# Kernel tuning notes

Measured on AMD Instinct MI355X. Metric: run time of the kernel, lower is better.

## Reference

```python
import jax
import jax.numpy as jnp
from jax import lax

D_MODEL = 1024
BATCH = 8
SEQ = 4096
DEPTH = 4

GRID_W = 64
CTX_LEN = 256
N_EVEN = (DEPTH + 1) // 2
N_ODD = DEPTH // 2
D_FF = 4 * D_MODEL
N_MOD = 6
EPS = 1e-6

ML_DK = 128
ML_DV = 128
ML_HEADS = D_MODEL // (2 * ML_DV)
ML_QK = ML_HEADS * ML_DK
ML_W = ML_HEADS * ML_DV
ML_CHUNK = 128
GATE_CAP = 15.0

AT_DH = 64
AT_HEADS = D_MODEL // (2 * AT_DH)
AT_KV_HEADS = AT_HEADS // 4
AT_GROUP = AT_HEADS // AT_KV_HEADS
AT_W = AT_HEADS * AT_DH
AT_KV_W = AT_KV_HEADS * AT_DH
WINDOW = 128
AT_BLOCK = 128
ROPE_BASE = 10000.0

EV_SIZES = (ML_QK, ML_QK, ML_W, ML_W, 4 * ML_HEADS, AT_W, AT_KV_W, AT_KV_W)
P_EVEN = 2 * ML_QK + 2 * ML_W + 4 * ML_HEADS + AT_W + 2 * AT_KV_W
MIX_W = ML_W + AT_W

RW_HEAD = 64
RW_HEADS = D_MODEL // RW_HEAD
RW_DECAY_LORA = 64
RW_AAA_LORA = 64
RW_GATE_LORA = 160
RW_LN_EPS = 64e-5


def split_points():
    pts, acc = [], 0
    for s in EV_SIZES[:-1]:
        acc += s
        pts.append(acc)
    return pts


def rmsnorm(u, g):
    uf = u.astype(jnp.float32)
    y = uf * lax.rsqrt(jnp.mean(uf * uf, axis=-1, keepdims=True) + EPS)
    return (y * g.astype(jnp.float32)).astype(u.dtype)


def softcap(u):
    return GATE_CAP * jnp.tanh(u / GATE_CAP)


def modulate(u, lc, shift_c, scale_c, shift_l, scale_l):
    uc = u[:, :lc] * (1 + scale_c) + shift_c
    ul = u[:, lc:] * (1 + scale_l[:, None]) + shift_l[:, None]
    return jnp.concatenate([uc, ul], axis=1)


def apply_gate(y, lc, gate_c, gate_l):
    return jnp.concatenate([y[:, :lc] * gate_c, y[:, lc:] * gate_l[:, None]], axis=1)


def dir_order(u, lc):
    return jnp.concatenate([jnp.flip(u[:, :lc], axis=1), jnp.flip(u[:, lc:], axis=1)], axis=1)


def seq_order(u, lc, d):
    return u if d == 0 else dir_order(u, lc)


def seg_shift(u, lc, step):
    t = u.shape[1]
    pos = jnp.arange(t)
    if step == 1:
        s = jnp.pad(u, ((0, 0), (1, 0), (0, 0)))[:, :-1]
        border = (pos == 0) | (pos == lc)
    else:
        s = jnp.pad(u, ((0, 0), (0, 1), (0, 0)))[:, 1:]
        border = (pos == lc - 1) | (pos == t - 1)
    return jnp.where(border[None, :, None], jnp.zeros((), u.dtype), s)


def axial_rope(u, rows):
    f32 = jnp.float32
    half = AT_DH // 2
    quarter = half // 2
    inv = ROPE_BASE ** (-jnp.arange(quarter, dtype=f32) / quarter)
    rpos = jnp.repeat(jnp.arange(rows, dtype=f32), GRID_W)
    cpos = jnp.tile(jnp.arange(GRID_W, dtype=f32), rows)

    def rot(xh, pos):
        ang = pos[:, None] * inv[None, :]
        cos = jnp.cos(ang)[None, :, None, :].astype(xh.dtype)
        sin = jnp.sin(ang)[None, :, None, :].astype(xh.dtype)
        x1, x2 = xh[..., :quarter], xh[..., quarter:]
        return jnp.concatenate([x1 * cos - x2 * sin, x1 * sin + x2 * cos], axis=-1)

    return jnp.concatenate([rot(u[..., :half], rpos), rot(u[..., half:], cpos)], axis=-1)


def band_blocks(u):
    b, s = u.shape[0], u.shape[1]
    nb = s // AT_BLOCK
    up = jnp.pad(u, ((0, 0), (AT_BLOCK, AT_BLOCK), (0, 0), (0, 0)))
    up = up.reshape(b, nb + 2, AT_BLOCK, AT_KV_HEADS, AT_DH)
    return jnp.concatenate([up[:, :-2], up[:, 1:-1], up[:, 2:]], axis=2)


def window_attention(q, k, v, lc, rows, q_g, k_g, sink):
    f32 = jnp.float32
    q = rmsnorm(q, q_g)
    k = rmsnorm(k, k_g)
    qc, kc, vc = q[:, :lc], k[:, :lc], v[:, :lc]
    ql = axial_rope(q[:, lc:], rows)
    kl = axial_rope(k[:, lc:], rows)
    vl = v[:, lc:]
    b, s = ql.shape[0], ql.shape[1]
    nb = s // AT_BLOCK
    nk = 3 * AT_BLOCK
    scale = AT_DH ** -0.5
    sink_hg = sink.astype(f32).reshape(1, 1, AT_KV_HEADS, AT_GROUP, 1, 1)
    qlb = ql.reshape(b, nb, AT_BLOCK, AT_KV_HEADS, AT_GROUP, AT_DH)
    kb, vb = band_blocks(kl), band_blocks(vl)
    s_band = jnp.einsum('bnqhgd,bnkhd->bnhgqk', qlb, kb).astype(f32) * scale
    s_ctx = jnp.einsum('bnqhgd,bkhd->bnhgqk', qlb, kc).astype(f32) * scale
    qi = jnp.arange(AT_BLOCK)[:, None]
    ki = jnp.arange(nk)[None, :]
    in_window = jnp.abs(ki - AT_BLOCK - qi) <= WINDOW
    kpos = (jnp.arange(nb)[:, None] - 1) * AT_BLOCK + jnp.arange(nk)[None, :]
    in_range = (kpos >= 0) & (kpos < s)
    valid = in_window[None] & in_range[:, None, :]
    s_band = jnp.where(valid[None, :, None, None], s_band, -jnp.inf)
    sink_l = jnp.broadcast_to(sink_hg, s_band.shape[:-1] + (1,))
    p = jax.nn.softmax(jnp.concatenate([s_band, s_ctx, sink_l], axis=-1), axis=-1)
    ol = (jnp.einsum('bnhgqk,bnkhd->bnqhgd', p[..., :nk].astype(v.dtype), vb)
          + jnp.einsum('bnhgqk,bkhd->bnqhgd', p[..., nk:nk + lc].astype(v.dtype), vc))
    ol = ol.reshape(b, s, AT_W)
    qcg = qc.reshape(b, lc, AT_KV_HEADS, AT_GROUP, AT_DH)
    s_cc = jnp.einsum('bqhgd,bkhd->bhgqk', qcg, kc).astype(f32) * scale
    sink_c = jnp.broadcast_to(sink_hg[0], s_cc.shape[:-1] + (1,))
    pc = jax.nn.softmax(jnp.concatenate([s_cc, sink_c], axis=-1), axis=-1)[..., :lc]
    oc = jnp.einsum('bhgqk,bkhd->bqhgd', pc.astype(v.dtype), vc).reshape(b, lc, AT_W)
    return jnp.concatenate([oc, ol], axis=1)


def mlstm_chunk_scan(q, k, v, ig, lf):
    b, h, t, dk = q.shape
    dv = v.shape[-1]
    L = ML_CHUNK
    nc = t // L

    def chunks(u):
        return jnp.moveaxis(u.reshape(u.shape[:2] + (nc, L) + u.shape[3:]), 2, 0)

    lower = jnp.tril(jnp.ones((L, L), dtype=bool))

    def step(carry, xs):
        C, n, m = carry
        qc, kc, vc, ic, fc = xs
        bcum = jnp.cumsum(fc, axis=-1)
        dlog = bcum[..., :, None] - bcum[..., None, :] + ic[..., None, :]
        dlog = jnp.where(lower, dlog, -jnp.inf)
        inter = bcum + m[..., None]
        mt = jnp.maximum(jnp.max(dlog, axis=-1), inter)
        dw = jnp.exp(dlog - mt[..., None])
        iw = jnp.exp(inter - mt)
        sc = jnp.einsum('bhtk,bhsk->bhts', qc, kc) * dw
        num = (jnp.einsum('bhts,bhsv->bhtv', sc, vc)
               + iw[..., None] * jnp.einsum('bhvk,bhtk->bhtv', C, qc))
        den = jnp.maximum(jnp.abs(jnp.sum(sc, axis=-1) + iw * jnp.einsum('bhk,bhtk->bht', n, qc)),
                          jnp.exp(-mt))
        hout = num / den[..., None]
        bl = bcum[..., -1]
        ws_log = bl[..., None] - bcum + ic
        m_new = jnp.maximum(bl + m, jnp.max(ws_log, axis=-1))
        ws = jnp.exp(ws_log - m_new[..., None])
        carry_decay = jnp.exp(bl + m - m_new)
        C = carry_decay[..., None, None] * C + jnp.einsum('bhsv,bhsk->bhvk', vc * ws[..., None], kc)
        n = carry_decay[..., None] * n + jnp.einsum('bhs,bhsk->bhk', ws, kc)
        return (C, n, m_new), hout

    f32 = jnp.float32
    init = (jnp.zeros((b, h, dv, dk), f32), jnp.zeros((b, h, dk), f32), jnp.zeros((b, h), f32))
    _, hs = lax.scan(step, init, (chunks(q), chunks(k), chunks(v), chunks(ig), chunks(lf)))
    return jnp.moveaxis(hs, 0, 2).reshape(b, h, t, dv)


def mlstm_mixer(q, k, v, o, gates, lc, f_bias, out_g):
    f32 = jnp.float32
    b, t, _ = q.shape
    qh = q.reshape(b, t, ML_HEADS, ML_DK).astype(f32)
    kh = k.reshape(b, t, ML_HEADS, ML_DK).astype(f32) * (ML_DK ** -0.5)
    vh = v.reshape(b, t, ML_HEADS, ML_DV).astype(f32)
    g = gates.reshape(b, t, 2, 2, ML_HEADS).astype(f32)
    ig = softcap(g[:, :, :, 0])
    lf = jax.nn.log_sigmoid(softcap(g[:, :, :, 1] + f_bias.astype(f32)))
    outs = []
    for d in range(2):
        def bhtd(u):
            return jnp.moveaxis(seq_order(u, lc, d), 2, 1)
        hd = mlstm_chunk_scan(bhtd(qh), bhtd(kh), bhtd(vh), bhtd(ig[:, :, d]), bhtd(lf[:, :, d]))
        outs.append(seq_order(jnp.moveaxis(hd, 1, 2), lc, d))
    hsum = rmsnorm(outs[0] + outs[1], out_g.reshape(ML_HEADS, ML_DV))
    return (hsum.reshape(b, t, ML_W) * jax.nn.sigmoid(o.astype(f32))).astype(q.dtype)


def even_mixer(h, lc, rows, w_in, b_in, w_out, f_bias, out_g, q_g, k_g, sink):
    b, t, _ = h.shape
    p = h @ w_in + b_in
    mq, mk, mv, mo, mg, aq, ak, av = jnp.split(p, split_points(), axis=-1)
    ym = mlstm_mixer(mq, mk, mv, mo, mg, lc, f_bias, out_g)
    ya = window_attention(aq.reshape(b, t, AT_HEADS, AT_DH), ak.reshape(b, t, AT_KV_HEADS, AT_DH),
                          av.reshape(b, t, AT_KV_HEADS, AT_DH), lc, rows, q_g, k_g, sink)
    return jnp.concatenate([ym, ya], axis=-1) @ w_out


def rwkv7_scan(r, w, k, v, a, bb):
    b, t, h, n = r.shape

    def step(S, xs):
        rt, wt, kt, vt, at, bt = xs
        S = (S * wt[:, :, None, :]
             + jnp.einsum('bhvk,bhk->bhv', S, at)[..., None] * bt[:, :, None, :]
             + vt[..., None] * kt[:, :, None, :])
        return S, jnp.einsum('bhvk,bhk->bhv', S, rt)

    xs = tuple(jnp.moveaxis(u, 1, 0) for u in (r, w, k, v, a, bb))
    _, y = lax.scan(step, jnp.zeros((b, h, n, n), jnp.float32), xs)
    return jnp.moveaxis(y, 0, 1)


def rwkv7_mixer(u, lc, mu, w_rkv, w0, w1, w2, a0, a1, a2, g1, g2, k_k, k_a, r_k, ln_g, ln_b, w_out):
    f32 = jnp.float32
    b, t, d_model = u.shape
    d_prev = seg_shift(u, lc, 1) - u
    d_next = seg_shift(u, lc, -1) - u
    xr, xw, xk, xv, xa, xg = [u + mu[i, 0] * d_prev + mu[i, 1] * d_next for i in range(6)]
    r = xr @ w_rkv[0]
    k = xk @ w_rkv[1]
    v = xv @ w_rkv[2]
    gate = jax.nn.sigmoid(xg @ g1) @ g2

    def heads(z):
        return z.reshape(b, t, RW_HEADS, RW_HEAD).astype(f32)

    kk = heads(k * k_k)
    kk = kk * lax.rsqrt(jnp.maximum(jnp.sum(kk * kk, axis=-1, keepdims=True), 1e-24))
    rh, vh = heads(r), heads(v)
    outs, bonus = [], []
    for d in range(2):
        w_log = -jax.nn.softplus(-(w0[d] + jnp.tanh(xw @ w1[d]) @ w2[d])) - 0.5
        decay = jnp.exp(-jnp.exp(heads(w_log)))
        a = jax.nn.sigmoid(a0[d] + (xa @ a1[d]) @ a2[d])
        kd = heads(k * (1 + (a - 1) * k_a))
        args = [seq_order(z, lc, d) for z in (rh, decay, kd, vh, -kk, kk * heads(a))]
# ... rest of the reference not shown
```

## Files before the change

kernel.hip:

```cpp
#include <hip/hip_runtime.h>
#include <hip/hip_cooperative_groups.h>
#include <cstdint>
#include <cstdio>
namespace cg = cooperative_groups;

#define LAS __attribute__((address_space(3)))
#define DI __device__ __forceinline__
typedef unsigned short bf16_t;
typedef short bf16x8 __attribute__((ext_vector_type(8)));
typedef float f32x4 __attribute__((ext_vector_type(4)));
typedef unsigned u32x4 __attribute__((ext_vector_type(4)));
typedef unsigned u32x2 __attribute__((ext_vector_type(2)));
typedef float f32x2 __attribute__((ext_vector_type(2)));

constexpr int NB = 8, LC = 256, SL = 4096, T = LC + SL, D = 1024, M = NB * T, FF = 4096;
constexpr int PW = 2816;
constexpr int QROWS = 2 * T;
constexpr int NTHREADS = 512;
constexpr int LDS_BYTES = 155648;
#ifndef PH
#define PH 0x7fff
#endif

constexpr size_t MiB = 1u << 20;
// ... 32 lines not shown
    asm volatile("" : "+s"(base));
    return *(const void* const CAS*)(base + off);
}
#define IN(k) ((const float*)kload(8 * (k)))
#define OUTP() ((float*)kload(272))
#define WSP() ((unsigned char*)kload(280))

DI unsigned f2bf(float f) { unsigned u = __builtin_bit_cast(unsigned, f); return (u + 0x7fffu + ((u >> 16) & 1u)) >> 16; }
DI unsigned pk2(float lo, float hi) { return f2bf(lo) | (f2bf(hi) << 16); }
DI float bflo(unsigned u) { return __builtin_bit_cast(float, u << 16); }
DI float bfhi(unsigned u) { return __builtin_bit_cast(float, u & 0xffff0000u); }
DI float bf1(bf16_t h) { return __builtin_bit_cast(float, ((unsigned)h) << 16); }
DI float sigmoidf_(float x) { return 1.f / (1.f + __expf(-x)); }
DI float tanhf_(float x) { float e = __expf(2.f * x); return 1.f - 2.f / (e + 1.f); }
DI float softcap_(float u) { return 15.f * tanhf_(u * (1.f / 15.f)); }
template <int CTRL> DI float dppmov(float x) { return __builtin_bit_cast(float, __builtin_amdgcn_update_dpp(0, __builtin_bit_cast(int, x), CTRL, 0xf, 0xf, true)); }
DI float red16(float x) { x += dppmov<0xB1>(x); x += dppmov<0x4E>(x); x += dppmov<0x141>(x); x += dppmov<0x140>(x); return x; }
DI float red8(float x) { x += dppmov<0xB1>(x); x += dppmov<0x4E>(x); x += dppmov<0x141>(x); return x; }
DI float red4(float x) { x += dppmov<0xB1>(x); x += dppmov<0x4E>(x); return x; }
DI int sgpr_opaque(int v) { asm volatile("" : "+s"(v)); return v; }
#define BIDX() sgpr_opaque((int)__builtin_amdgcn_workgroup_id_x())
#define GDIM() sgpr_opaque((int)__ockl_get_num_groups(0))
DI int tid_opaque() { int t = threadIdx.x; asm volatile("" : "+v"(t)); return t; }
DI float wave_sum(float v) {
#pragma unroll
    for (int o = 1; o < 64; o <<= 1) v += __shfl_xor(v, o);
    return v;
}
DI int tok_of(int d, int i) { if (i < LC) return d ? (LC - 1 - i) : i; return d ? (LC + SL - 1 - (i - LC)) : i; }
DI float* zrow(unsigned char* ws, float* out, int m) {
    const int b = m / T, t = m - b * T;
    return t < LC ? (float*)(ws + WS_ZC) + (size_t)(b * LC + t) * D : out + (size_t)(b * SL + t - LC) * D;
}
DI const float* modp(const unsigned char* ws, int layer, int who, int idx) { return (const float*)(ws + WS_MOD) + ((size_t)(layer * 9 + who) * 6 + idx) * D; }

template <int NT, int KS>
DI void mm16(const LAS bf16_t* A, int lda, const LAS bf16_t* B, int ldb, f32x4 (&acc)[NT], int fr, int fq) {
#pragma unroll
    for (int ks = 0; ks < KS; ++ks) {
        const bf16x8 a = *(const LAS bf16x8*)(A + fr * lda + ks * 32 + fq * 8);
#pragma unroll
        for (int nt = 0; nt < NT; ++nt) {
            const bf16x8 b = *(const LAS bf16x8*)(B + (nt * 16 + fr) * ldb + ks * 32 + fq * 8);
            acc[nt] = __builtin_amdgcn_mfma_f32_16x16x32_bf16(b, a, acc[nt], 0, 0, 0);
        }
    }
}

namespace pg8 {
constexpr int BM = 256, BK = 64, HALF = 128, HTB = HALF * BK * 2, NXCD = 8, WGM = 8;
__host__ __device__ __forceinline__ int lds_byte(int r, int c) { const int st = (r >> 4) * 2 + (c >> 5), rr = r & 15, cc = c & 31, ob = rr * 64 + cc * 2; return st * 1024 + (ob ^ (((ob >> 9) & 1) << 5)); }
__host__ __device__ __forceinline__ void stage_rc(int b, int& R, int& C) { const int st = b / 1024, sb = b % 1024, swz = sb ^ (((sb >> 9) & 1) << 5); R = (st >> 1) * 16 + swz / 64; C = (st & 1) * 32 + (swz % 64) / 2; }
__host__ __device__ __forceinline__ int perm32(int rho) { const int n = rho >> 4, i = rho & 15; return 8 * (i >> 2) + 4 * n + (i & 3); }
struct Unit { int pm, pn; };
struct StaticOrder {
    int nM, nN, nwg, G, c, skipctx;
    __device__ void init(int nM_, int nN_, int G_, int c_, int skipctx_ = 0) { skipctx = skipctx_; nM = skipctx_ ? nM_ / 17 * 16 : nM_; nN = nN_; nwg = nM * nN; G = G_; c = c_; }
    __device__ bool next(int i, Unit& u) const {
        const long L = (long)i * G + c; if (L >= nwg) return false;
        int wgid = (int)L; { const int q = nwg / NXCD, r = nwg % NXCD, xcd = wgid % NXCD, off = wgid / NXCD; wgid = (xcd < r ? xcd * (q + 1) : r * (q + 1) + (xcd - r) * q) + off; }
        const int nig = WGM * nN, gid = wgid / nig, fm = gid * WGM, gsz = (nM - fm) < WGM ? (nM - fm) : WGM;
        u.pm = fm + ((wgid % nig) % gsz); u.pn = (wgid % nig) / gsz; if (skipctx) u.pm = (u.pm >> 4) * 17 + 1 + (u.pm & 15); return true;
    }
};
DI unsigned cvt_pk_bf16(float lo, float hi) { unsigned r; asm volatile("v_cvt_pk_bf16_f32 %0, %1, %2" : "=v"(r) : "v"(lo), "v"(hi)); return r; }

// ... 107 lines not shown
            const f32x4 b0 = *(const f32x4*)(bias + oc), b1 = *(const f32x4*)(bias + oc + 4);
#pragma unroll
            for (int ai = 0; ai < 2; ++ai)
#pragma unroll
                for (int m = 0; m < 4; ++m) {
                    const int row = row0 + ai * 128 + m * 16;
                    const f32x4 v0 = acc[ai][bj][m][0] + b0, v1 = acc[ai][bj][m][1] + b1;
                    if (col < 2816) { u32x4 w; w.x = pg8::cvt_pk_bf16(v0[0], v0[1]); w.y = pg8::cvt_pk_bf16(v0[2], v0[3]); w.z = pg8::cvt_pk_bf16(v1[0], v1[1]); w.w = pg8::cvt_pk_bf16(v1[2], v1[3]);
                        *(u32x4*)(Pb + (size_t)row * PW + col) = w; }
                    else { float* g = G + (size_t)row * 16 + (col - 2816); *(f32x4*)g = v0; *(f32x4*)(g + 4) = v1; }
                }
        }
    }
};
struct EpiRelu2 {
    bf16_t* O; int ldc;
    DI void operator()(const f32x4 (&acc)[2][2][4][2], const Unit& u, int wr, int wc, int fr, int fq) const {
        const int row0 = u.pm * 256 + wr * 64 + fr, col0 = u.pn * 256 + wc * 32 + 8 * fq;
#pragma unroll
        for (int ai = 0; ai < 2; ++ai)
#pragma unroll
            for (int m = 0; m < 4; ++m)
#pragma unroll
                for (int bj = 0; bj < 2; ++bj) {
                    f32x4 v0 = acc[ai][bj][m][0], v1 = acc[ai][bj][m][1];
#pragma unroll
                    for (int e = 0; e < 4; ++e) { float a = fmaxf(v0[e], 0.f); v0[e] = a * a; float b = fmaxf(v1[e], 0.f); v1[e] = b * b; }
                    u32x4 w; w.x = pg8::cvt_pk_bf16(v0[0], v0[1]); w.y = pg8::cvt_pk_bf16(v0[2], v0[3]); w.z = pg8::cvt_pk_bf16(v1[0], v1[1]); w.w = pg8::cvt_pk_bf16(v1[2], v1[3]);
                    *(u32x4*)(O + (size_t)(row0 + ai * 128 + m * 16) * ldc + col0 + bj * 128) = w;
                }
    }
};
struct EpiResid {
    unsigned char* ws; float* out; int layer, gidx;
    DI void operator()(const f32x4 (&acc)[2][2][4][2], const Unit& u, int wr, int wc, int fr, int fq) const {
        const int b = u.pm / 17, jt = u.pm - b * 17;
        const int who = jt == 0 ? 8 : b;
        const float* gate = modp(ws, layer, who, gidx);
        float* zb = jt == 0 ? (float*)(ws + WS_ZC) + (size_t)(b * LC) * D : out + (size_t)(b * SL + (jt - 1) * 256) * D;
        const int r0 = wr * 64 + fr, col0 = u.pn * 256 + wc * 32 + 8 * fq;
#pragma unroll
        for (int ai = 0; ai < 2; ++ai)
#pragma unroll
            for (int m = 0; m < 4; ++m)
#pragma unroll
                for (int bj = 0; bj < 2; ++bj) {
                    const int col = col0 + bj * 128;
                    const f32x4 g0 = *(const f32x4*)(gate + col), g1 = *(const f32x4*)(gate + col + 4);
                    float* zp = zb + (size_t)(r0 + ai * 128 + m * 16) * D + col;
                    f32x4 z0 = *(f32x4*)zp, z1 = *(f32x4*)(zp + 4);
                    z0 += g0 * acc[ai][bj][m][0]; z1 += g1 * acc[ai][bj][m][1];
                    *(f32x4*)zp = z0; *(f32x4*)(zp + 4) = z1;
                    __builtin_amdgcn_sched_barrier(0);
                }
    }
};
struct EpiRwkv {
    bf16_t* RKV; bf16_t* L1; bf16_t* G1; int rowbase;
    DI void operator()(const f32x4 (&acc)[2][2][4][2], const Unit& u, int wr, int wc, int fr, int fq) const {
        const int row0 = rowbase + u.pm * 256 + wr * 64 + fr;
#pragma unroll
        for (int bj = 0; bj < 2; ++bj) {
            const int c = bj * 128 + wc * 32 + 8 * fq;
            if (u.pn >= 12 && u.pn < 14 && bj == 1) continue;
#pragma unroll
            for (int ai = 0; ai < 2; ++ai)
#pragma unroll
                for (int m = 0; m < 4; ++m) {
                    const int row = row0 + ai * 128 + m * 16;
                    f32x4 v0 = acc[ai][bj][m][0], v1 = acc[ai][bj][m][1];
                    bf16_t* dst;
                    if (u.pn < 12) dst = RKV + (size_t)(u.pn >> 2) * M * D + (size_t)row * D + (u.pn & 3) * 256 + c;
                    else if (u.pn == 12) {
#pragma unroll
                        for (int e = 0; e < 4; ++e) { v0[e] = tanhf_(v0[e]); v1[e] = tanhf_(v1[e]); }
                        dst = L1 + (size_t)row * 256 + c;
                    } else if (u.pn == 13) dst = L1 + (size_t)row * 256 + 128 + c;
                    else {
#pragma unroll
                        for (int e = 0; e < 4; ++e) { v0[e] = c < 160 ? sigmoidf_(v0[e]) : 0.f; v1[e] = c < 160 ? sigmoidf_(v1[e]) : 0.f; }
                        dst = G1 + (size_t)row * 256 + c;
                    }
                    u32x4 w; w.x = pg8::cvt_pk_bf16(v0[0], v0[1]); w.y = pg8::cvt_pk_bf16(v0[2], v0[3]); w.z = pg8::cvt_pk_bf16(v1[0], v1[1]); w.w = pg8::cvt_pk_bf16(v1[2], v1[3]);
                    *(u32x4*)dst = w;
                }
        }
    }
};

DI int colmap(int kind, int n) {
    if (kind == 0) return n;
    if (kind == 1) return evmap(n);
    if (kind == 2) return n < 128 ? (n >> 6) * 65536 + (n & 63) : -1;
    return n < 160 ? n : -1;
}
DI void transpose_tiles(const float* src, int ldw, int Ks, bf16_t* dst, int Nn, int Kd, int kind, LAS float* tile) {
    const int tid = tid_opaque(), ntn = Nn / 64, ntk = Kd / 64;
    for (int it = BIDX(); it < ntn * ntk; it += GDIM()) {
        const int n0 = (it % ntn) * 64, k0 = (it / ntn) * 64;
        { const int nn = tid & 63, kk = tid >> 6; const int off = colmap(kind, n0 + nn);
#pragma unroll
          for (int i = 0; i < 8; ++i) { const int k = k0 + kk + 8 * i; float v = 0.f; if (off >= 0 && k < Ks) v = src[(size_t)k * ldw + off]; tile[(kk + 8 * i) * 65 + nn] = v; } }
        __syncthreads();
        { const int nn = tid >> 3, kc = tid & 7; const LAS float* s = tile + (kc * 8) * 65 + nn;
          u32x4 o; o.x = pk2(s[0], s[65]); o.y = pk2(s[2 * 65], s[3 * 65]); o.z = pk2(s[4 * 65], s[5 * 65]); o.w = pk2(s[6 * 65], s[7 * 65]);
          *(u32x4*)(dst + (size_t)(n0 + nn) * Kd + k0 + kc * 8) = o; }
        __syncthreads();
    }
}
DI void phase_setup(LAS unsigned char* lds) {
    const int tid = tid_opaque(), G = GDIM(); unsigned char* ws = WSP();
    { const size_t nx = (size_t)NB * SL * D / 4, nc = (size_t)NB * LC * D / 4;
      const f32x4* x4 = (const f32x4*)IN(0); f32x4* o4 = (f32x4*)OUTP();
      for (size_t i = (size_t)BIDX() * NTHREADS + tid; i < nx; i += (size_t)G * NTHREADS) o4[i] = x4[i];
      const f32x4* c4 = (const f32x4*)IN(2); f32x4* z4 = (f32x4*)(ws + WS_ZC);
      for (size_t i = (size_t)BIDX() * NTHREADS + tid; i < nc; i += (size_t)G * NTHREADS) z4[i] = c4[i]; }
    if (BIDX() == 0) { float* tab = (float*)(ws + WS_TAB);
        for (int e = tid; e < 1024; e += NTHREADS) { const int pos = e >> 4, i = e & 15;
            const float inv = exp2f(-(float)i * 0.83048202372184058696f);
            const float ang = (float)pos * inv; const float k = rintf(ang * 0.15915494309189533577f);
            float r = fmaf(-k, 6.28125f, ang); r = fmaf(-k, 1.9353071795864769e-3f, r);
            tab[e] = __cosf(r); tab[1024 + e] = __sinf(r); } }
    { LAS float* sv = (LAS float*)lds;
      LAS float* red = sv + 9 * 1024;
      { const float* cin = IN(1); const float* cctx = IN(3);
      for (int e = tid; e < 9 * 1024; e += NTHREADS) { const int who = e >> 10, k = e & 1023; const float c = who < 8 ? cin[who * D + k] : cctx[k]; sv[e] = c * sigmoidf_(c); } }
      const float* adaw = IN(4); const float* adab = IN(5);
      __syncthreads();
      for (int it = BIDX(); it < 4 * 48; it += G) {
          const int l = it / 48, n0 = (it % 48) * 128; const int kp = tid >> 7, nn = tid & 127;
          const float* w = adaw + (size_t)l * D * 6144 + n0 + nn;
          float a[9];
#pragma unroll
          for (int i = 0; i < 9; ++i) a[i] = 0.f;
          for (int k = kp * 256; k < kp * 256 + 256; ++k) { const float wv = w[(size_t)k * 6144];
#pragma unroll
              for (int i = 0; i < 9; ++i) a[i] = fmaf(sv[i * 1024 + k], wv, a[i]); }
#pragma unroll
          for (int i = 0; i < 9; ++i) red[(kp * 9 + i) * 128 + nn] = a[i];
          __syncthreads();
          if (kp == 0) { const float bias = adab[l * 6144 + n0 + nn];
#pragma unroll
              for (int i = 0; i < 9; ++i) { const float s = red[i * 128 + nn] + red[(9 + i) * 128 + nn] + red[(18 + i) * 128 + nn] + red[(27 + i) * 128 + nn];
                  ((float*)(ws + WS_MOD))[((size_t)(l * 9 + i)) * 6144 + n0 + nn] = s + bias; } }
          __syncthreads();
      } }
    LAS float* tile = (LAS float*)lds;
    for (int j = 0; j < 2; ++j) {
        transpose_tiles(IN(10) + (size_t)j * D * 2832, 2832, D, (bf16_t*)(ws + W_IN_T) + (size_t)j * 3072 * D, 3072, D, 1, tile);
        transpose_tiles(IN(12) + (size_t)j * D * D, D, D, (bf16_t*)(ws + W_EVO_T) + (size_t)j * D * D, D, D, 0, tile);
        for (int i = 0; i < 3; ++i) transpose_tiles(IN(19) + (size_t)(j * 3 + i) * D * D, D, D, (bf16_t*)(ws + W_RKVL_T) + (size_t)j * 3840 * D + (size_t)i * D * D, D, D, 0, tile);
        transpose_tiles(IN(21) + (size_t)j * 2 * D * 64, 64, D, (bf16_t*)(ws + W_RKVL_T) + (size_t)j * 3840 * D + (size_t)3072 * D, 256, D, 2, tile);
        transpose_tiles(IN(24) + (size_t)j * 2 * D * 64, 64, D, (bf16_t*)(ws + W_RKVL_T) + (size_t)j * 3840 * D + (size_t)3328 * D, 256, D, 2, tile);
        transpose_tiles(IN(26) + (size_t)j * D * 160, 160, D, (bf16_t*)(ws + W_RKVL_T) + (size_t)j * 3840 * D + (size_t)3584 * D, 256, D, 3, tile);
        for (int d = 0; d < 2; ++d) {
            transpose_tiles(IN(22) + (size_t)(j * 2 + d) * 64 * D, D, 64, (bf16_t*)(ws + W_2W_T) + (size_t)(j * 2 + d) * D * 64, D, 64, 0, tile);
            transpose_tiles(IN(25) + (size_t)(j * 2 + d) * 64 * D, D, 64, (bf16_t*)(ws + W_2A_T) + (size_t)(j * 2 + d) * D * 64, D, 64, 0, tile);
        }
        transpose_tiles(IN(27) + (size_t)j * 160 * D, D, 160, (bf16_t*)(ws + W_G2_T) + (size_t)j * D * 192, D, 192, 0, tile);
        transpose_tiles(IN(33) + (size_t)j * D * D, D, D, (bf16_t*)(ws + W_RWO_T) + (size_t)j * D * D, D, D, 0, tile);
    }
    for (int l = 0; l < 4; ++l) {
        transpose_tiles(IN(8) + (size_t)l * D * FF, FF, D, (bf16_t*)(ws + W_M1_T) + (size_t)l * FF * D, FF, D, 0, tile);
        transpose_tiles(IN(9) + (size_t)l * FF * D, D, FF, (bf16_t*)(ws + W_M2_T) + (size_t)l * D * FF, D, FF, 0, tile);
    }
}

DI void phase_norm(int layer, const float* g, int sidx, bf16_t* dst) {
    const int tid0 = tid_opaque(); const int lane = tid0 & 63, wave = tid0 >> 6; unsigned char* ws = WSP(); float* outp = OUTP();
    const int nw = GDIM() * 8;
    for (int m0 = BIDX() * 8 + wave; m0 < M; m0 += 2 * nw) {
        const int m1 = m0 + nw; const bool has1 = m1 < M; const int m1c = has1 ? m1 : m0;
        const float* z0 = zrow(ws, outp, m0); const float* z1 = zrow(ws, outp, m1c);
        f32x4 v0[4], v1[4]; float ss0 = 0.f, ss1 = 0.f;
#pragma unroll
        for (int j = 0; j < 4; ++j) { v0[j] = *(const f32x4*)(z0 + 4 * lane + 256 * j); v1[j] = *(const f32x4*)(z1 + 4 * lane + 256 * j); }
#pragma unroll
        for (int j = 0; j < 4; ++j) { ss0 += v0[j][0] * v0[j][0] + v0[j][1] * v0[j][1] + v0[j][2] * v0[j][2] + v0[j][3] * v0[j][3]; ss1 += v1[j][0] * v1[j][0] + v1[j][1] * v1[j][1] + v1[j][2] * v1[j][2] + v1[j][3] * v1[j][3]; }
#pragma unroll
        for (int o = 1; o < 64; o <<= 1) { ss0 += __shfl_xor(ss0, o); ss1 += __shfl_xor(ss1, o); }
#pragma unroll
        for (int r = 0; r < 2; ++r) {
            if (r == 1 && !has1) break;
            const int m = r ? m1 : m0; const int b = m / T, t = m - b * T; const int who = t < LC ? 8 : b;
            const float* sh = modp(ws, layer, who, sidx); const float* sc = modp(ws, layer, who, sidx + 1);
            const float rstd = rsqrtf((r ? ss1 : ss0) * (1.f / D) + 1e-6f);
#pragma unroll
            for (int j = 0; j < 4; ++j) { const int c = 4 * lane + 256 * j;
                const f32x4 gg = *(const f32x4*)(g + c), s1 = *(const f32x4*)(sc + c), s0 = *(const f32x4*)(sh + c);
                f32x4 y = (r ? v1[j] : v0[j]) * rstd * gg; y = y * (s1 + 1.f) + s0;
                u32x2 w; w.x = pk2(y[0], y[1]); w.y = pk2(y[2], y[3]);
                *(u32x2*)(dst + (size_t)m * D + c) = w; }
        }
    }
}

DI void mlstm_item(int j, int item, LAS unsigned char* lds) {
    unsigned char* ws = WSP();
    const int tid = tid_opaque(), wave = __builtin_amdgcn_readfirstlane(tid >> 6), lane = tid & 63, fr = lane & 15, fq = lane >> 4;
    const int b = item >> 5, head = (item >> 3) & 3, d = (item >> 2) & 1, vq = item & 3;
    LAS bf16_t* Qs = (LAS bf16_t*)lds; LAS bf16_t* KPs = Qs + 128 * 136; LAS bf16_t* KTs = KPs + 128 * 136;
    LAS bf16_t* VTs = KTs + 128 * 136; LAS bf16_t* VWs = VTs + 48 * 136; LAS bf16_t* Cs = VWs + 48 * 136;
    LAS float* lfs = (LAS float*)(Cs + 48 * 136); LAS float* ics = lfs + 128; LAS float* gs = ics + 128; LAS float* bcs = gs + 128;
    LAS float* wss = bcs + 128; LAS float* ats = wss + 128; LAS float* scal = ats + 128;
    const bf16_t* Pb = (const bf16_t*)(ws + EV_P); const float* Gt = (const float*)(ws + EV_G);
    bf16_t* HB = (bf16_t*)(ws + EV_HB) + (size_t)d * M * 512;
// ... 169 lines not shown
#pragma unroll
            for (int nt = 0; nt < 8; ++nt)
#pragma unroll
                for (int e = 0; e < 4; ++e) { const float tf = fmaf(sgnf, (float)(nt * 16 + e), basef);
                    s[nt][e] += fminf(tf, 0.f) * 1.0e30f; mx = fmaxf(mx, s[nt][e]); }
            mx = fmaxf(mx, __shfl_xor(mx, 16)); mx = fmaxf(mx, __shfl_xor(mx, 32));
            const float mn = fmaxf(mr[g], mx); const float alpha = __expf(mr[g] - mn);
            float rs = 0.f;
#pragma unroll
            for (int nt = 0; nt < 8; ++nt) { float o[4];
#pragma unroll
                for (int e = 0; e < 4; ++e) { o[e] = __expf(s[nt][e] - mn); rs += o[e]; }
                u32x2 w2; w2.x = pk2(o[0], o[1]); w2.y = pk2(o[2], o[3]);
                *(LAS u32x2*)(Ps + qi * 136 + nt * 16 + fq * 4) = w2; }
            rs += __shfl_xor(rs, 16); rs += __shfl_xor(rs, 32);
            lr[g] = lr[g] * alpha + rs; mr[g] = mn;
#pragma unroll
            for (int i = 0; i < 4; ++i) O[g][i] *= alpha;
            mm16<4, 4>(Ps + wave * 16 * 136, 136, VTs, 136, O[g], fr, fq);
        }
    }
    { const size_t mrow = (size_t)b * T + tq0 + wave * 16 + fr;
#pragma unroll
      for (int g = 0; g < 4; ++g) { const float inv = 1.f / lr[g];
#pragma unroll
          for (int nt = 0; nt < 4; ++nt) { const f32x4 o = O[g][nt] * inv; u32x2 w2; w2.x = pk2(o[0], o[1]); w2.y = pk2(o[2], o[3]);
              *(u32x2*)(Pb + mrow * PW + 512 + (kvh * 4 + g) * 64 + nt * 16 + fq * 4) = w2; } } }
    __syncthreads();
}

DI void phase_ml_combine(int j) {
    const int tid0 = tid_opaque(); const int lane = tid0 & 63, wave = tid0 >> 6; unsigned char* ws = WSP();
    bf16_t* Pb = (bf16_t*)(ws + EV_P); const bf16_t* H0 = (const bf16_t*)(ws + EV_HB); const bf16_t* H1 = H0 + (size_t)M * 512;
    const float* og = IN(14) + j * 512; const int nw = GDIM() * 8; const int col = lane * 8;
    float ogv[8];
#pragma unroll
    for (int e = 0; e < 8; ++e) ogv[e] = og[col + e];
    for (int m0 = BIDX() * 8 + wave; m0 < M; m0 += 2 * nw) {
        const int m1 = (m0 + nw < M) ? m0 + nw : m0; const bool has1 = m0 + nw < M;
        u32x4 a[2], c[2], o[2];
#pragma unroll
        for (int r = 0; r < 2; ++r) { const size_t m = r ? m1 : m0; a[r] = *(const u32x4*)(H0 + m * 512 + col); c[r] = *(const u32x4*)(H1 + m * 512 + col); o[r] = *(const u32x4*)(Pb + m * PW + 2048 + col); }
#pragma unroll
        for (int r = 0; r < 2; ++r) {
            if (r == 1 && !has1) break;
            const size_t m = r ? m1 : m0;
            const unsigned av[4] = {a[r].x, a[r].y, a[r].z, a[r].w}, cv[4] = {c[r].x, c[r].y, c[r].z, c[r].w}, ov[4] = {o[r].x, o[r].y, o[r].z, o[r].w};
            float s[8]; float ss = 0.f;
#pragma unroll
            for (int e = 0; e < 4; ++e) { s[2 * e] = bflo(av[e]) + bflo(cv[e]); s[2 * e + 1] = bfhi(av[e]) + bfhi(cv[e]); ss += s[2 * e] * s[2 * e] + s[2 * e + 1] * s[2 * e + 1]; }
            ss = red16(ss); const float rstd = rsqrtf(ss * (1.f / 128.f) + 1e-6f);
            unsigned w[4];
#pragma unroll
            for (int e = 0; e < 4; ++e) { const float y0 = s[2 * e] * rstd * ogv[2 * e] * sigmoidf_(bflo(ov[e])); const float y1 = s[2 * e + 1] * rstd * ogv[2 * e + 1] * sigmoidf_(bfhi(ov[e])); w[e] = pk2(y0, y1); }
            u32x4 wv; wv.x = w[0]; wv.y = w[1]; wv.z = w[2]; wv.w = w[3];
            *(u32x4*)(Pb + m * PW + col) = wv;
        }
    }
}

DI void phase_rw_mix(int layer, int j, int q, LAS unsigned char* lds) {
    const int tid = tid_opaque(), lane = tid & 63, wave = tid >> 6; unsigned char* ws = WSP(); float* outp = OUTP();
    LAS float* hs = (LAS float*)lds;
    const float* g = IN(6) + layer * D; const float* mu = IN(18) + (size_t)j * 12 * D;
    bf16_t* X = (bf16_t*)(ws + OD_XQ);
    for (int it = BIDX(); it < QROWS / 17; it += GDIM()) {
        const int lr0 = it * 17, m0 = q * QROWS + lr0; const int b = m0 / T, t0 = m0 - b * T;
        __syncthreads();
        for (int rr = wave; rr < 19; rr += 8) {
            const int t = t0 - 1 + rr;
            if (t < 0 || t >= T) {
#pragma unroll
                for (int jj = 0; jj < 4; ++jj) *(LAS f32x4*)(hs + rr * 1024 + 4 * lane + 256 * jj) = (f32x4){0.f, 0.f, 0.f, 0.f};
            } else {
                const int who = t < LC ? 8 : b; const float* sh = modp(ws, layer, who, 0); const float* sc = modp(ws, layer, who, 1);
                const float* z = zrow(ws, outp, b * T + t); f32x4 v[4]; float ss = 0.f;
#pragma unroll
                for (int jj = 0; jj < 4; ++jj) { v[jj] = *(const f32x4*)(z + 4 * lane + 256 * jj); ss += v[jj][0] * v[jj][0] + v[jj][1] * v[jj][1] + v[jj][2] * v[jj][2] + v[jj][3] * v[jj][3]; }
                const float rstd = rsqrtf(wave_sum(ss) * (1.f / D) + 1e-6f);
#pragma unroll
                for (int jj = 0; jj < 4; ++jj) { const int c = 4 * lane + 256 * jj;
                    const f32x4 gg = *(const f32x4*)(g + c), a1 = *(const f32x4*)(sc + c), a0 = *(const f32x4*)(sh + c);
                    f32x4 y = v[jj] * rstd * gg; y = y * (a1 + 1.f) + a0; *(LAS f32x4*)(hs + rr * 1024 + c) = y; }
            }
        }
        __syncthreads();
        const int c4 = tid & 255, rh = tid >> 8;
        f32x4 mu0[6], mu1[6];
#pragma unroll
        for (int i = 0; i < 6; ++i) { mu0[i] = *(const f32x4*)(mu + (size_t)(i * 2) * D + 4 * c4); mu1[i] = *(const f32x4*)(mu + (size_t)(i * 2 + 1) * D + 4 * c4); }
// ... 241 lines not shown
        }
    }
    __syncthreads();
}

DI void gsync(cg::grid_group& grid) {
    asm volatile("s_waitcnt vmcnt(0) lgkmcnt(0)" ::: "memory");
    grid.sync();
    asm volatile("" ::: "memory");
}
__global__ void __launch_bounds__(NTHREADS) fwd_megakernel(Params P) {
    extern __shared__ __attribute__((aligned(16))) unsigned char lds_raw[];
    LAS unsigned char* lds = (LAS unsigned char*)lds_raw;
    LAS unsigned char* ldsc = (LAS unsigned char*)16u;
    cg::grid_group grid = cg::this_grid();
    const int G = GDIM(), bid = BIDX();
    volatile LAS unsigned* xst = (volatile LAS unsigned*)(lds + 155136);
    if (threadIdx.x < 2) xst[threadIdx.x] = 0u;
    __syncthreads();
    const XcdBarrier xbar = xcd_barrier_post((unsigned*)(WSP() + WS_BAR), xst);

#pragma unroll 1
    for (int s = 0; s < 45; ++s) {
        int layer = 0, op = 0, q = 0;
        if (s > 0) { int r = s - 1;
            if (r < 8) layer = 0; else if (r < 22) { layer = 1; r -= 8; } else if (r < 30) { layer = 2; r -= 22; } else { layer = 3; r -= 30; }
            if ((layer & 1) == 0) op = r < 5 ? 1 + r : 11 + (r - 5);
            else { if (r < 8) { op = 6 + (r & 1); q = r >> 1; } else op = r < 11 ? 8 + (r - 8) : 11 + (r - 11); } }
        const int j = layer >> 1;
        const int bl = sgpr_opaque(bid), Gl = sgpr_opaque(G);
        LAS unsigned char* ldsl = lds; asm volatile("" : "+s"(ldsl));
        switch (op) {
        case 0: phase_setup(ldsl); break;
        case 1: phase_norm(layer, IN(6) + layer * D, 0, (bf16_t*)(WSP() + EV_H)); break;
        case 2: { unsigned char* ws = WSP(); pg8::StaticOrder S; S.init(M / 256, 12, Gl, bl);
              ADense af{(const bf16_t*)(ws + EV_H), D};
              EpiEvenIn E{(bf16_t*)(ws + EV_P), (float*)(ws + EV_G), IN(11) + j * 2832};
              pg8::gemm_phase(ldsl, af, (const bf16_t*)(ws + W_IN_T) + (size_t)j * 3072 * D, D, D, S, E); } break;
        case 3: for (int it = bl; it < 256; it += Gl) mlstm_item(j, it, ldsc);
                for (int it = bl; it < 544; it += Gl) attn_tile(j, it, ldsc); break;
        case 4: phase_ml_combine(j); break;
        case 5: { unsigned char* ws = WSP(); pg8::StaticOrder S; S.init(M / 256, 4, Gl, bl);
              ADense af{(const bf16_t*)(ws + EV_P), PW};
              EpiResid E{ws, OUTP(), layer, 2};
              pg8::gemm_phase(ldsl, af, (const bf16_t*)(ws + W_EVO_T) + (size_t)j * D * D, PW, D, S, E); } break;
        case 6: phase_rw_mix(layer, j, q, ldsc); break;
        case 7: { unsigned char* ws = WSP(); pg8::StaticOrder S; S.init(QROWS / 256, 15, Gl, bl);
              ARwkv af{(const bf16_t*)(ws + OD_XQ)};
              EpiRwkv E{(bf16_t*)(ws + OD_RKV), (bf16_t*)(ws + OD_L1), (bf16_t*)(ws + OD_G1), q * QROWS};
              pg8::gemm_phase(ldsl, af, (const bf16_t*)(ws + W_RKVL_T) + (size_t)j * 3840 * D, D, D, S, E); } break;
        case 8: for (int it = bl; it < 256; it += Gl) rwkv_scan_item(j, it, ldsc); break;
        case 9: for (int it = bl; it < (M / 128) * 4; it += Gl) rwkv_post_tile(j, it, ldsc); break;
        case 10: { unsigned char* ws = WSP(); pg8::StaticOrder S; S.init(M / 256, 4, Gl, bl);
              ADense af{(const bf16_t*)(ws + OD_RKV), D};
              EpiResid E{ws, OUTP(), layer, 2};
              pg8::gemm_phase(ldsl, af, (const bf16_t*)(ws + W_RWO_T) + (size_t)j * D * D, D, D, S, E); } break;
        case 11: phase_norm(layer, IN(7) + layer * D, 3, (bf16_t*)(WSP() + ML_H)); break;
        case 12: { unsigned char* ws = WSP(); pg8::StaticOrder S; S.init(M / 256, 16, Gl, bl, layer == 3);
              ADense af{(const bf16_t*)(ws + ML_H), D};
              EpiRelu2 E{(bf16_t*)(ws + ML_HID), FF};
              pg8::gemm_phase(ldsl, af, (const bf16_t*)(ws + W_M1_T) + (size_t)layer * FF * D, D, D, S, E); } break;
        default: { unsigned char* ws = WSP(); pg8::StaticOrder S; S.init(M / 256, 4, Gl, bl, layer == 3);
              ADense af{(const bf16_t*)(ws + ML_HID), FF};
              EpiResid E{ws, OUTP(), layer, 5};
              pg8::gemm_phase(ldsl, af, (const bf16_t*)(ws + W_M2_T) + (size_t)layer * D * FF, FF, FF, S, E); } break;
        }
        if (s == 0) gsync(grid);
        else if (s < 44) xcd_barrier(xbar);
    }
}

extern "C" void kernel_launch(void* const* d_in, const int* in_sizes, int n_in, void* d_out, int out_size, void* d_ws, size_t ws_size, hipStream_t stream) {
    static int grid_blocks = 0;
    if (grid_blocks == 0) {
        if (n_in != 34 || ws_size < WS_NEED) { fprintf(stderr, "kernel_launch: unexpected n_in %d / ws_size %zu (need %zu)\n", n_in, ws_size, (size_t)WS_NEED); grid_blocks = -1; return; }
        int dev = 0, cus = 0, per_cu = 0;
        hipGetDevice(&dev);
        hipDeviceGetAttribute(&cus, hipDeviceAttributeMultiprocessorCount, dev);
        if (hipFuncSetAttribute((const void*)fwd_megakernel, hipFuncAttributeMaxDynamicSharedMemorySize, LDS_BYTES) != hipSuccess) fprintf(stderr, "kernel_launch: hipFuncSetAttribute failed\n");
        hipOccupancyMaxActiveBlocksPerMultiprocessor(&per_cu, (const void*)fwd_megakernel, NTHREADS, LDS_BYTES);
        (void)hipGetLastError();
        if (per_cu < 1) per_cu = 1;
        grid_blocks = cus * 1;
    }
    if (grid_blocks < 0) return;
    if (hipMemsetAsync((char*)d_ws + WS_BAR, 0, XCD_BAR_WORDS * 4, stream) != hipSuccess) { fprintf(stderr, "kernel_launch: hipMemsetAsync of the barrier words failed\n"); return; }
    Params p{};
    for (int i = 0; i < 34; ++i) p.in[i] = (const float*)d_in[i];
    p.out = (float*)d_out; p.ws = (unsigned char*)d_ws;
    void* args[] = {&p};
    hipError_t e = hipLaunchCooperativeKernel((const void*)fwd_megakernel, dim3(grid_blocks), dim3(NTHREADS), args, LDS_BYTES, stream);
    if (e != hipSuccess) fprintf(stderr, "cooperative launch failed: %s (grid %d)\n", hipGetErrorString(e), grid_blocks);
}
```

Baseline: 8.304 ms.

## Read initial residual from inputs directly and skip dead context work in last layer

Removes the setup copy of the input sequence and context into the output and workspace residual buffers. The first layer's norm and residual epilogue now read the original inputs instead, and write the result to the usual destinations. The final RWKV post-processing skips context-row tiles and the final output projection uses the last-layer ordering flag, which avoids computing context rows that are dropped. It also simplifies the ml_combine loop to one row per wave, which may lose some memory-level parallelism.

```diff
diff --git a/kernel.hip b/kernel.hip
--- a/kernel.hip
+++ b/kernel.hip
@@ -88,6 +88,10 @@
     const int b = m / T, t = m - b * T;
     return t < LC ? (float*)(ws + WS_ZC) + (size_t)(b * LC + t) * D : out + (size_t)(b * SL + t - LC) * D;
 }
+DI const float* zrow_src(const float* zc, const float* zl, int m) {
+    const int b = m / T, t = m - b * T;
+    return t < LC ? zc + (size_t)(b * LC + t) * D : zl + (size_t)(b * SL + t - LC) * D;
+}
 DI const float* modp(const unsigned char* ws, int layer, int who, int idx) { return (const float*)(ws + WS_MOD) + ((size_t)(layer * 9 + who) * 6 + idx) * D; }
 
 template <int NT, int KS>
@@ -261,12 +265,13 @@
     }
 };
 struct EpiResid {
-    unsigned char* ws; float* out; int layer, gidx;
+    unsigned char* ws; float* out; int layer, gidx; const float* zcs; const float* zls;
     DI void operator()(const f32x4 (&acc)[2][2][4][2], const Unit& u, int wr, int wc, int fr, int fq) const {
         const int b = u.pm / 17, jt = u.pm - b * 17;
         const int who = jt == 0 ? 8 : b;
         const float* gate = modp(ws, layer, who, gidx);
         float* zb = jt == 0 ? (float*)(ws + WS_ZC) + (size_t)(b * LC) * D : out + (size_t)(b * SL + (jt - 1) * 256) * D;
+        const float* zs = jt == 0 ? zcs + (size_t)(b * LC) * D : zls + (size_t)(b * SL + (jt - 1) * 256) * D;
         const int r0 = wr * 64 + fr, col0 = u.pn * 256 + wc * 32 + 8 * fq;
 #pragma unroll
         for (int ai = 0; ai < 2; ++ai)
@@ -276,8 +281,8 @@
                 for (int bj = 0; bj < 2; ++bj) {
                     const int col = col0 + bj * 128;
                     const f32x4 g0 = *(const f32x4*)(gate + col), g1 = *(const f32x4*)(gate + col + 4);
-                    float* zp = zb + (size_t)(r0 + ai * 128 + m * 16) * D + col;
-                    f32x4 z0 = *(f32x4*)zp, z1 = *(f32x4*)(zp + 4);
+                    const size_t zo = (size_t)(r0 + ai * 128 + m * 16) * D + col; float* zp = zb + zo; const float* zq = zs + zo;
+                    f32x4 z0 = *(const f32x4*)zq, z1 = *(const f32x4*)(zq + 4);
                     z0 += g0 * acc[ai][bj][m][0]; z1 += g1 * acc[ai][bj][m][1];
                     *(f32x4*)zp = z0; *(f32x4*)(zp + 4) = z1;
                     __builtin_amdgcn_sched_barrier(0);
@@ -339,11 +344,6 @@
 }
 DI void phase_setup(LAS unsigned char* lds) {
     const int tid = tid_opaque(), G = GDIM(); unsigned char* ws = WSP();
-    { const size_t nx = (size_t)NB * SL * D / 4, nc = (size_t)NB * LC * D / 4;
-      const f32x4* x4 = (const f32x4*)IN(0); f32x4* o4 = (f32x4*)OUTP();
-      for (size_t i = (size_t)BIDX() * NTHREADS + tid; i < nx; i += (size_t)G * NTHREADS) o4[i] = x4[i];
-      const f32x4* c4 = (const f32x4*)IN(2); f32x4* z4 = (f32x4*)(ws + WS_ZC);
-      for (size_t i = (size_t)BIDX() * NTHREADS + tid; i < nc; i += (size_t)G * NTHREADS) z4[i] = c4[i]; }
     if (BIDX() == 0) { float* tab = (float*)(ws + WS_TAB);
         for (int e = tid; e < 1024; e += NTHREADS) { const int pos = e >> 4, i = e & 15;
             const float inv = exp2f(-(float)i * 0.83048202372184058696f);
@@ -395,12 +395,13 @@
     }
 }
 
-DI void phase_norm(int layer, const float* g, int sidx, bf16_t* dst) {
-    const int tid0 = tid_opaque(); const int lane = tid0 & 63, wave = tid0 >> 6; unsigned char* ws = WSP(); float* outp = OUTP();
+DI void phase_norm(int layer, const float* g, int sidx, bf16_t* dst, bool first) {
+    const int tid0 = tid_opaque(); const int lane = tid0 & 63, wave = tid0 >> 6; unsigned char* ws = WSP();
+    const float* zcs = first ? IN(2) : (const float*)(ws + WS_ZC); const float* zls = first ? IN(0) : (const float*)OUTP();
     const int nw = GDIM() * 8;
     for (int m0 = BIDX() * 8 + wave; m0 < M; m0 += 2 * nw) {
         const int m1 = m0 + nw; const bool has1 = m1 < M; const int m1c = has1 ? m1 : m0;
-        const float* z0 = zrow(ws, outp, m0); const float* z1 = zrow(ws, outp, m1c);
+        const float* z0 = zrow_src(zcs, zls, m0); const float* z1 = zrow_src(zcs, zls, m1c);
         f32x4 v0[4], v1[4]; float ss0 = 0.f, ss1 = 0.f;
 #pragma unroll
         for (int j = 0; j < 4; ++j) { v0[j] = *(const f32x4*)(z0 + 4 * lane + 256 * j); v1[j] = *(const f32x4*)(z1 + 4 * lane + 256 * j); }
@@ -636,30 +637,20 @@
 DI void phase_ml_combine(int j) {
     const int tid0 = tid_opaque(); const int lane = tid0 & 63, wave = tid0 >> 6; unsigned char* ws = WSP();
     bf16_t* Pb = (bf16_t*)(ws + EV_P); const bf16_t* H0 = (const bf16_t*)(ws + EV_HB); const bf16_t* H1 = H0 + (size_t)M * 512;
-    const float* og = IN(14) + j * 512; const int nw = GDIM() * 8; const int col = lane * 8;
-    float ogv[8];
-#pragma unroll
-    for (int e = 0; e < 8; ++e) ogv[e] = og[col + e];
-    for (int m0 = BIDX() * 8 + wave; m0 < M; m0 += 2 * nw) {
-        const int m1 = (m0 + nw < M) ? m0 + nw : m0; const bool has1 = m0 + nw < M;
-        u32x4 a[2], c[2], o[2];
-#pragma unroll
-        for (int r = 0; r < 2; ++r) { const size_t m = r ? m1 : m0; a[r] = *(const u32x4*)(H0 + m * 512 + col); c[r] = *(const u32x4*)(H1 + m * 512 + col); o[r] = *(const u32x4*)(Pb + m * PW + 2048 + col); }
-#pragma unroll
-        for (int r = 0; r < 2; ++r) {
-            if (r == 1 && !has1) break;
-            const size_t m = r ? m1 : m0;
-            const unsigned av[4] = {a[r].x, a[r].y, a[r].z, a[r].w}, cv[4] = {c[r].x, c[r].y, c[r].z, c[r].w}, ov[4] = {o[r].x, o[r].y, o[r].z, o[r].w};
-            float s[8]; float ss = 0.f;
-#pragma unroll
-            for (int e = 0; e < 4; ++e) { s[2 * e] = bflo(av[e]) + bflo(cv[e]); s[2 * e + 1] = bfhi(av[e]) + bfhi(cv[e]); ss += s[2 * e] * s[2 * e] + s[2 * e + 1] * s[2 * e + 1]; }
-            ss = red16(ss); const float rstd = rsqrtf(ss * (1.f / 128.f) + 1e-6f);
-            unsigned w[4];
-#pragma unroll
-            for (int e = 0; e < 4; ++e) { const float y0 = s[2 * e] * rstd * ogv[2 * e] * sigmoidf_(bflo(ov[e])); const float y1 = s[2 * e + 1] * rstd * ogv[2 * e + 1] * sigmoidf_(bfhi(ov[e])); w[e] = pk2(y0, y1); }
-            u32x4 wv; wv.x = w[0]; wv.y = w[1]; wv.z = w[2]; wv.w = w[3];
-            *(u32x4*)(Pb + m * PW + col) = wv;
-        }
+    const float* og = IN(14) + j * 512;
+    for (int m = BIDX() * 8 + wave; m < M; m += GDIM() * 8) {
+        const int col = lane * 8;
+        const u32x4 a = *(const u32x4*)(H0 + (size_t)m * 512 + col), c = *(const u32x4*)(H1 + (size_t)m * 512 + col), o = *(const u32x4*)(Pb + (size_t)m * PW + 2048 + col);
+        const unsigned av[4] = {a.x, a.y, a.z, a.w}, cv[4] = {c.x, c.y, c.z, c.w}, ov[4] = {o.x, o.y, o.z, o.w};
+        float s[8]; float ss = 0.f;
+#pragma unroll
+        for (int e = 0; e < 4; ++e) { s[2 * e] = bflo(av[e]) + bflo(cv[e]); s[2 * e + 1] = bfhi(av[e]) + bfhi(cv[e]); ss += s[2 * e] * s[2 * e] + s[2 * e + 1] * s[2 * e + 1]; }
+        ss = red16(ss); const float rstd = rsqrtf(ss * (1.f / 128.f) + 1e-6f);
+        unsigned w[4];
+#pragma unroll
+        for (int e = 0; e < 4; ++e) { const float y0 = s[2 * e] * rstd * og[col + 2 * e] * sigmoidf_(bflo(ov[e])); const float y1 = s[2 * e + 1] * rstd * og[col + 2 * e + 1] * sigmoidf_(bfhi(ov[e])); w[e] = pk2(y0, y1); }
+        u32x4 wv; wv.x = w[0]; wv.y = w[1]; wv.z = w[2]; wv.w = w[3];
+        *(u32x4*)(Pb + (size_t)m * PW + col) = wv;
     }
 }
 
@@ -967,7 +958,7 @@
         LAS unsigned char* ldsl = lds; asm volatile("" : "+s"(ldsl));
         switch (op) {
         case 0: phase_setup(ldsl); break;
-        case 1: phase_norm(layer, IN(6) + layer * D, 0, (bf16_t*)(WSP() + EV_H)); break;
+        case 1: phase_norm(layer, IN(6) + layer * D, 0, (bf16_t*)(WSP() + EV_H), layer == 0); break;
         case 2: { unsigned char* ws = WSP(); pg8::StaticOrder S; S.init(M / 256, 12, Gl, bl);
               ADense af{(const bf16_t*)(ws + EV_H), D};
               EpiEvenIn E{(bf16_t*)(ws + EV_P), (float*)(ws + EV_G), IN(11) + j * 2832};
@@ -977,7 +968,7 @@
         case 4: phase_ml_combine(j); break;
         case 5: { unsigned char* ws = WSP(); pg8::StaticOrder S; S.init(M / 256, 4, Gl, bl);
               ADense af{(const bf16_t*)(ws + EV_P), PW};
-              EpiResid E{ws, OUTP(), layer, 2};
+              EpiResid E{ws, OUTP(), layer, 2, layer == 0 ? IN(2) : (const float*)(ws + WS_ZC), layer == 0 ? IN(0) : (const float*)OUTP()};
               pg8::gemm_phase(ldsl, af, (const bf16_t*)(ws + W_EVO_T) + (size_t)j * D * D, PW, D, S, E); } break;
         case 6: phase_rw_mix(layer, j, q, ldsc); break;
         case 7: { unsigned char* ws = WSP(); pg8::StaticOrder S; S.init(QROWS / 256, 15, Gl, bl);
@@ -985,19 +976,19 @@
               EpiRwkv E{(bf16_t*)(ws + OD_RKV), (bf16_t*)(ws + OD_L1), (bf16_t*)(ws + OD_G1), q * QROWS};
               pg8::gemm_phase(ldsl, af, (const bf16_t*)(ws + W_RKVL_T) + (size_t)j * 3840 * D, D, D, S, E); } break;
         case 8: for (int it = bl; it < 256; it += Gl) rwkv_scan_item(j, it, ldsc); break;
-        case 9: for (int it = bl; it < (M / 128) * 4; it += Gl) rwkv_post_tile(j, it, ldsc); break;
-        case 10: { unsigned char* ws = WSP(); pg8::StaticOrder S; S.init(M / 256, 4, Gl, bl);
+        case 9: for (int it = bl; it < (M / 128) * 4; it += Gl) { if (layer == 3 && ((it >> 2) % 34) < 2) continue; rwkv_post_tile(j, it, ldsc); } break;
+        case 10: { unsigned char* ws = WSP(); pg8::StaticOrder S; S.init(M / 256, 4, Gl, bl, layer == 3);
               ADense af{(const bf16_t*)(ws + OD_RKV), D};
-              EpiResid E{ws, OUTP(), layer, 2};
+              EpiResid E{ws, OUTP(), layer, 2, (const float*)(ws + WS_ZC), (const float*)OUTP()};
               pg8::gemm_phase(ldsl, af, (const bf16_t*)(ws + W_RWO_T) + (size_t)j * D * D, D, D, S, E); } break;
-        case 11: phase_norm(layer, IN(7) + layer * D, 3, (bf16_t*)(WSP() + ML_H)); break;
+        case 11: phase_norm(layer, IN(7) + layer * D, 3, (bf16_t*)(WSP() + ML_H), false); break;
         case 12: { unsigned char* ws = WSP(); pg8::StaticOrder S; S.init(M / 256, 16, Gl, bl, layer == 3);
               ADense af{(const bf16_t*)(ws + ML_H), D};
               EpiRelu2 E{(bf16_t*)(ws + ML_HID), FF};
               pg8::gemm_phase(ldsl, af, (const bf16_t*)(ws + W_M1_T) + (size_t)layer * FF * D, D, D, S, E); } break;
         default: { unsigned char* ws = WSP(); pg8::StaticOrder S; S.init(M / 256, 4, Gl, bl, layer == 3);
               ADense af{(const bf16_t*)(ws + ML_HID), FF};
-              EpiResid E{ws, OUTP(), layer, 5};
+              EpiResid E{ws, OUTP(), layer, 5, (const float*)(ws + WS_ZC), (const float*)OUTP()};
               pg8::gemm_phase(ldsl, af, (const bf16_t*)(ws + W_M2_T) + (size_t)layer * D * FF, FF, FF, S, E); } break;
         }
         if (s == 0) gsync(grid);
```

Result: no change. 8.262 ms (-0.5%).
